# Optimization experiments

Measured on AMD Instinct MI355X. Metric: run time of the kernel, lower is better.

Reference implementation:

```python
"""Hybrid decoder block with parallel head groups (Hymba-style integration).

One layer: h = x + W_out [DiffAttn(q,k,v) ; MultiScalePool(u)], where q|k|v|u are column partitions of a
single combined projection of RMSNorm(x); then h = h + ConvGatedMLP(RMSNorm(h)); output = RMSNorm(h).
Inputs: x (BATCH, SEQ, D_MODEL) float32, positions (BATCH, SEQ) int32, per-layer weights stacked on a
leading DEPTH axis. Output: (BATCH, SEQ, D_MODEL). All mixers are causal.
"""
import math
import jax, jax.numpy as jnp
from jax import lax

D_MODEL = 4096
BATCH = 4
SEQ = 4096
DEPTH = 1

MIX_WIDTH = D_MODEL
ATTN_WIDTH = MIX_WIDTH // 2
POOL_WIDTH = MIX_WIDTH - ATTN_WIDTH
DIFF_HEAD_DIM = 128
N_DIFF_HEADS = ATTN_WIDTH // (2 * DIFF_HEAD_DIM)
V_HEAD_DIM = 2 * DIFF_HEAD_DIM
ROPE_DIM = DIFF_HEAD_DIM // 4
ROPE_THETA = 500000.0
Q_BLOCK = 128
SUBLN_EPS = 1e-5
POOL_WINDOWS = (2, 4, 8, 16)
N_POOL_GROUPS = len(POOL_WINDOWS)
POOL_GROUP_DIM = POOL_WIDTH // N_POOL_GROUPS
MAX_WINDOW = max(POOL_WINDOWS)
IN_WIDTH = 3 * ATTN_WIDTH + POOL_WIDTH
D_FF = ((8 * D_MODEL // 3 + 255) // 256) * 256
CONV_WIDTH = 3
NORM_EPS = 1e-5
POS_OFFSET_MAX = 1024


def rms_norm(x, g, eps):
    x32 = x.astype(jnp.float32)
    y = x32 * lax.rsqrt(jnp.mean(x32 * x32, axis=-1, keepdims=True) + eps)
    return (y * g.astype(jnp.float32)).astype(x.dtype)


def apply_partial_rope(t, cos, sin):
    half = ROPE_DIM // 2
    t32 = t[..., :ROPE_DIM].astype(jnp.float32)
    t1, t2 = t32[..., :half], t32[..., half:]
    rot = jnp.concatenate([t1 * cos - t2 * sin, t2 * cos + t1 * sin], axis=-1).astype(t.dtype)
    return jnp.concatenate([rot, t[..., ROPE_DIM:]], axis=-1)


def diff_attention(q, k, v, lam, subln_g, lambda_init):
    B, S = q.shape[0], q.shape[1]
    q = q * (DIFF_HEAD_DIM ** -0.5)
    outs = []
    for blk in range(S // Q_BLOCK):
        q0 = blk * Q_BLOCK
        kv_len = q0 + Q_BLOCK
        qb = q[:, q0:kv_len]
        kb = k[:, :kv_len]
        vb = v[:, :kv_len]
        s = jnp.einsum('bqhcd,bkhcd->bhcqk', qb, kb).astype(jnp.float32)
        q_idx = q0 + jnp.arange(Q_BLOCK)
        k_idx = jnp.arange(kv_len)
        mask = k_idx[None, :] <= q_idx[:, None]
        s = jnp.where(mask, s, -1e30)
        p = jax.nn.softmax(s, axis=-1)
        a = (p[:, :, 0] - lam * p[:, :, 1]).astype(v.dtype)
        outs.append(jnp.einsum('bhqk,bkhe->bqhe', a, vb))
    o = jnp.concatenate(outs, axis=1)
    o = rms_norm(o, subln_g, SUBLN_EPS) * (1.0 - lambda_init)
    return o.reshape(B, S, ATTN_WIDTH)


def multiscale_pool(u, w_pool, pool_scale):
    B, S, _ = u.shape
    u32 = u.astype(jnp.float32).reshape(B, S, N_POOL_GROUPS, POOL_GROUP_DIM)
    c = jnp.cumsum(u32, axis=1)
    c_pad = jnp.pad(c, ((0, 0), (MAX_WINDOW, 0), (0, 0), (0, 0)))
    counts_base = jnp.arange(1, S + 1)
    groups = []
    for g, w in enumerate(POOL_WINDOWS):
        lagged = c_pad[:, MAX_WINDOW - w:MAX_WINDOW - w + S, g]
        count = jnp.minimum(counts_base, w).astype(jnp.float32)
        mean = (c[:, :, g] - lagged) / count[None, :, None]
        groups.append(mean - u32[:, :, g])
    pooled = jnp.stack(groups, axis=2).astype(u.dtype)
    y = jnp.einsum('bsgc,gcd->bsgd', pooled, w_pool).reshape(B, S, POOL_WIDTH)
    return y * pool_scale


def setup_inputs(seed: int = 0) -> dict:
    key = jax.random.key(seed)
    ks = jax.random.split(key, 20)
    f32 = jnp.float32
    x = jax.random.normal(ks[0], (BATCH, SEQ, D_MODEL), f32)
    offsets = jax.random.randint(ks[1], (BATCH, 1), 0, POS_OFFSET_MAX, dtype=jnp.int32)
    positions = (offsets + jnp.arange(SEQ, dtype=jnp.int32)[None, :]).astype(jnp.int32)
    norm1_g = 1.0 + 0.02 * jax.random.normal(ks[2], (DEPTH, D_MODEL), f32)
    w_in = jax.random.normal(ks[3], (DEPTH, D_MODEL, IN_WIDTH), f32) * D_MODEL ** -0.5
    lambda_q1 = 0.1 * jax.random.normal(ks[4], (DEPTH, DIFF_HEAD_DIM), f32)
    lambda_k1 = 0.1 * jax.random.normal(ks[5], (DEPTH, DIFF_HEAD_DIM), f32)
    lambda_q2 = 0.1 * jax.random.normal(ks[6], (DEPTH, DIFF_HEAD_DIM), f32)
    lambda_k2 = 0.1 * jax.random.normal(ks[7], (DEPTH, DIFF_HEAD_DIM), f32)
    subln_g = 1.0 + 0.02 * jax.random.normal(ks[8], (DEPTH, V_HEAD_DIM), f32)
    w_pool = jax.random.normal(ks[9], (DEPTH, N_POOL_GROUPS, POOL_GROUP_DIM, POOL_GROUP_DIM), f32) * POOL_GROUP_DIM ** -0.5
    pool_scale = 1.0 + 0.02 * jax.random.normal(ks[10], (DEPTH, POOL_WIDTH), f32)
    w_out = jax.random.normal(ks[11], (DEPTH, MIX_WIDTH, D_MODEL), f32) * MIX_WIDTH ** -0.5
    norm2_g = 1.0 + 0.02 * jax.random.normal(ks[12], (DEPTH, D_MODEL), f32)
    w_gate = jax.random.normal(ks[13], (DEPTH, D_MODEL, D_FF), f32) * D_MODEL ** -0.5
    w_up = jax.random.normal(ks[14], (DEPTH, D_MODEL, D_FF), f32) * D_MODEL ** -0.5
    conv_w = jax.random.normal(ks[15], (DEPTH, CONV_WIDTH, D_FF), f32) * CONV_WIDTH ** -0.5
    conv_b = 0.01 * jax.random.normal(ks[16], (DEPTH, D_FF), f32)
    w_down = jax.random.normal(ks[17], (DEPTH, D_FF, D_MODEL), f32) * D_FF ** -0.5
    norm_f_g = 1.0 + 0.02 * jax.random.normal(ks[18], (D_MODEL,), f32)
    return {'x': x, 'positions': positions, 'norm1_g': norm1_g, 'w_in': w_in,
            'lambda_q1': lambda_q1, 'lambda_k1': lambda_k1, 'lambda_q2': lambda_q2, 'lambda_k2': lambda_k2,
            'subln_g': subln_g, 'w_pool': w_pool, 'pool_scale': pool_scale, 'w_out': w_out,
            'norm2_g': norm2_g, 'w_gate': w_gate, 'w_up': w_up, 'conv_w': conv_w, 'conv_b': conv_b,
            'w_down': w_down, 'norm_f_g': norm_f_g}


def reference(x, positions, norm1_g, w_in, lambda_q1, lambda_k1, lambda_q2, lambda_k2, subln_g,
              w_pool, pool_scale, w_out, norm2_g, w_gate, w_up, conv_w, conv_b, w_down, norm_f_g):
    B, S, _ = x.shape
    inv_freq = 1.0 / (ROPE_THETA ** (jnp.arange(0, ROPE_DIM, 2, dtype=jnp.float32) / ROPE_DIM))
    angles = positions.astype(jnp.float32)[..., None] * inv_freq
    cos = jnp.cos(angles)[:, :, None, None, :]
    sin = jnp.sin(angles)[:, :, None, None, :]
    h = x
    for l in range(DEPTH):
        lambda_init = 0.8 - 0.6 * math.exp(-0.3 * l)
        n = rms_norm(h, norm1_g[l], NORM_EPS)
        proj = n @ w_in[l]
        q, k, v, u = jnp.split(proj, [ATTN_WIDTH, 2 * ATTN_WIDTH, 3 * ATTN_WIDTH], axis=-1)
        q = apply_partial_rope(q.reshape(B, S, N_DIFF_HEADS, 2, DIFF_HEAD_DIM), cos, sin)
        k = apply_partial_rope(k.reshape(B, S, N_DIFF_HEADS, 2, DIFF_HEAD_DIM), cos, sin)
        v = v.reshape(B, S, N_DIFF_HEADS, V_HEAD_DIM)
        lam = (jnp.exp(jnp.sum(lambda_q1[l].astype(jnp.float32) * lambda_k1[l].astype(jnp.float32)))
               - jnp.exp(jnp.sum(lambda_q2[l].astype(jnp.float32) * lambda_k2[l].astype(jnp.float32)))
               + lambda_init)
        attn_out = diff_attention(q, k, v, lam, subln_g[l], lambda_init)
        pool_out = multiscale_pool(u, w_pool[l], pool_scale[l])
        h = h + jnp.concatenate([attn_out, pool_out], axis=-1) @ w_out[l]
        n2 = rms_norm(h, norm2_g[l], NORM_EPS)
        gate = n2 @ w_gate[l]
        up = n2 @ w_up[l]
        gp = jnp.pad(gate, ((0, 0), (CONV_WIDTH - 1, 0), (0, 0)))
        cw = conv_w[l]
        conv = conv_b[l] + cw[0] * gp[:, 0:S]
        for j in range(1, CONV_WIDTH):
            conv = conv + cw[j] * gp[:, j:j + S]
        h = h + (jax.nn.silu(conv) * up) @ w_down[l]
    return rms_norm(h, norm_f_g, NORM_EPS)
```

## Files before the change

### kernel.hip

```cpp
#include <hip/hip_runtime.h>
#include <hip/hip_bf16.h>
#include <hip/hip_cooperative_groups.h>
#include <cstdio>
#include <cstdint>
namespace pg8 { __device__ __forceinline__ int mk_tid() { int t = threadIdx.x; asm volatile("" : "+v"(t)); return t; } }
namespace pg8 {
#define PG8_LAS __attribute__((address_space(3)))
typedef unsigned short bf16_t;
typedef short bf16x8 __attribute__((ext_vector_type(8)));
typedef float f32x4 __attribute__((ext_vector_type(4)));
typedef unsigned u32x4 __attribute__((ext_vector_type(4)));
constexpr int BM = 256, BK = 64, HALF = 128, HTB = HALF * BK * 2  , STAGE_BYTES = 8 * HTB, NXCD = 8, WGM = 8;

__host__ __device__ __forceinline__ int lds_byte(int r, int c) { const int st = (r >> 4) * 2 + (c >> 5), rr = r & 15, cc = c & 31, ob = rr * 64 + cc * 2; return st * 1024 + (ob ^ (((ob >> 9) & 1) << 5)); }
__host__ __device__ __forceinline__ void stage_rc(int b, int& R, int& C) { const int st = b / 1024, sb = b % 1024, swz = sb ^ (((sb >> 9) & 1) << 5); R = (st >> 1) * 16 + swz / 64; C = (st & 1) * 32 + (swz % 64) / 2; }
__host__ __device__ __forceinline__ int perm32(int rho) { const int n = rho >> 4, i = rho & 15; return 8 * (i >> 2) + 4 * n + (i & 3); }

struct Unit { int pm, pn, ka; };
struct Gemm { const bf16_t* A; const bf16_t* Bt; int M, N, K, lda, ldb; };
struct StaticOrder {
    int nM, nN, nwg, G, c;
    __host__ __device__ void init(int M, int N, int G_, int c_) { nM = M / BM; nN = N / BM; nwg = nM * nN; G = G_; c = c_; }
    __host__ __device__ bool next(int i, Unit& u) const {
        const long L = (long)i * G + c; if (L >= nwg) return false;
// ... 322 lines not shown
#pragma unroll
    for (int r = 0; r < 16; ++r) rli[r] = __builtin_amdgcn_rcpf(li_l[crow(r, hi)]);
    TOut* Ow = cur.O + (size_t)(wid * QBLK) * PITCH;
#pragma unroll
    for (int r = 0; r < 16; ++r) { const int orow = crow(r, hi);
#pragma unroll
        for (int d0 = 0; d0 < 4; ++d0) { const float v = o[d0][r] * rli[r];
            if constexpr (same_t<TOut, float>::v) { Ow[(size_t)orow * PITCH + d0 * 32 + r32] = v; }
            else { const float vn = __shfl_xor(v, 1);
                   if ((r32 & 1) == 0) *(unsigned*)(Ow + (size_t)orow * PITCH + d0 * 32 + r32) = cvtpk(v, vn); } } }
    if constexpr (F32) {
#pragma unroll
        for (int d0 = 0; d0 < 8; ++d0) S.qr[d0] = pack8(S.tq[2 * d0], S.tq[2 * d0 + 1]); }
    __syncthreads();
#undef RESC
#undef KBASE
#undef ACT
#undef MASKT
#undef SEAM_K0
#undef HALF_STEP
}
#undef ROW
#undef VMW
#undef VMWN
#undef SLOAD_H
#undef SWRITE_HK
#undef SWRITE_HV
#undef SWRITE_H
#undef SLOAD_F
#undef SWRITE_KF
#undef SWRITE_VF

}

namespace cg = cooperative_groups;
#define LAS __attribute__((address_space(3)))
typedef unsigned short bf16;
typedef unsigned v4u __attribute__((ext_vector_type(4)));
typedef unsigned v2u __attribute__((ext_vector_type(2)));
typedef float f32x4 __attribute__((ext_vector_type(4)));

constexpr int NB = 4, SEQ = 4096, DM = 4096, M = NB * SEQ, AW = 2048, PW = 2048, INW = 8192, DFF = 11008, NHEAD = 8;
constexpr float NORM_EPS = 1e-5f, SUBLN_EPS = 1e-5f;
constexpr int NWAVES = 8, NTHREADS = 512;
constexpr int LDS_BYTES = 147456;

constexpr size_t MiB = 1u << 20;
constexpr size_t WS_SS1 = 0, WS_SS2 = 64 * 1024;
constexpr size_t WS_BAR = 128 * 1024, WS_BAR_BYTES = 16 * 1024;
constexpr size_t WS_COS = 1 * MiB, WS_SIN = 2 * MiB;
constexpr size_t WS_WGATE = 4 * MiB;
constexpr size_t WS_WUP = 90 * MiB;
constexpr size_t WS_HB = 176 * MiB;
constexpr size_t WS_GATE = 304 * MiB;
constexpr size_t WS_HID = 648 * MiB;
constexpr size_t WS_WIN = 304 * MiB, WS_WOUT = 368 * MiB, WS_WPOOL = 400 * MiB;
constexpr size_t WS_N1 = 402 * MiB;
constexpr size_t WS_Q = 530 * MiB, WS_K = 594 * MiB, WS_V = 658 * MiB, WS_U = 722 * MiB;
constexpr size_t WS_POOLED = 786 * MiB, WS_O0 = 850 * MiB, WS_O1 = 914 * MiB;
constexpr size_t WS_END = 992 * MiB;
static_assert(WS_WGATE + (size_t)DFF * DM * 2 <= WS_WUP && WS_WUP + (size_t)DFF * DM * 2 <= WS_HB && WS_HB + (size_t)65 * 256 * DM * 2 <= WS_WOUT, "ws map 1");
static_assert(WS_GATE + (size_t)M * DFF * 2 <= WS_HID && WS_HID + (size_t)M * DFF * 2 <= WS_END, "ws map 2");
static_assert(WS_O1 + (size_t)M * 2048 * 2 <= WS_END && WS_WIN + (size_t)INW * DM * 2 <= WS_WOUT && WS_WOUT + (size_t)DM * DM * 2 <= WS_WPOOL && WS_WPOOL + 2 * MiB <= WS_N1, "ws map 3");

__device__ __forceinline__ float bf2f(unsigned short b) { return __uint_as_float((unsigned)b << 16); }
__device__ __forceinline__ float bflo(unsigned w) { return __uint_as_float(w << 16); }
__device__ __forceinline__ float bfhi(unsigned w) { return __uint_as_float(w & 0xffff0000u); }
__device__ __forceinline__ unsigned pk2(float lo, float hi) { return pg8::cvt_pk_bf16(lo, hi); }
__device__ __forceinline__ size_t blk_off(int row, int col, int ld) { return ((size_t)(row >> 4) * (ld >> 5) + (col >> 5)) * 512 + (row & 15) * 32 + (col & 31); }
__device__ __forceinline__ int hb_row(int t) { return t + 2 + 2 * (t / 254); }
__device__ __forceinline__ float wave_sum(float v) {
#pragma unroll
    for (int o = 1; o < 64; o <<= 1) v += __shfl_xor(v, o);
    return v;
}

namespace pg8 {
struct EpiQKVU {
    static constexpr bool PERM = true, AFTER_DRAIN = false, HALO = false, HB2 = false, ABLK = false;
    bf16_t* O; const float* cosT; const float* sinT;
    __device__ __forceinline__ void operator()(const f32x4 (&acc)[2][2][4][2], const Unit& u, int wr, int wc, int fr, int fq) const {
        const int t = u.pn >> 3;
        bf16_t* base = O + (size_t)t * ((size_t)M * 2048);
        const int row0 = u.pm * BM + wr * 64 + fr;
        const bool ev = (fr & 1) == 0;
        const int cst = (u.pn & 7) * BM + wc * 64 + 8 * fq + (ev ? 0 : 32);
        const bool rope = (t < 2) && ((wc & 1) == 0);
        const float sgn = (fq < 2) ? -1.f : 1.f;
#pragma unroll
        for (int ai = 0; ai < 2; ++ai) {
            f32x4 c0[4], c1[4], s0[4], s1[4];
            if (rope) {
#pragma unroll
                for (int m = 0; m < 4; ++m) { const size_t ro = (size_t)(row0 + ai * HALF + m * 16) * 16 + 8 * (fq & 1);
                    c0[m] = *(const f32x4*)(cosT + ro); c1[m] = *(const f32x4*)(cosT + ro + 4); s0[m] = *(const f32x4*)(sinT + ro); s1[m] = *(const f32x4*)(sinT + ro + 4); }
                asm volatile("" ::: "memory");
            }
#pragma unroll
            for (int m = 0; m < 4; ++m) {
                const int rowE = (row0 + ai * HALF + m * 16) & ~1;
                f32x4 v00 = acc[ai][0][m][0], v01 = acc[ai][0][m][1];
                const f32x4 v10 = acc[ai][1][m][0], v11 = acc[ai][1][m][1];
                if (rope) {
                    f32x4 p0, p1;
#pragma unroll
                    for (int j = 0; j < 4; ++j) { p0[j] = __shfl_xor(v00[j], 32); p1[j] = __shfl_xor(v01[j], 32); }
                    v00 = v00 * c0[m] + p0 * (s0[m] * sgn); v01 = v01 * c1[m] + p1 * (s1[m] * sgn);
                }
                u32x4 w0, w1;
                w0.x = cvt_pk_bf16(v00[0], v00[1]); w0.y = cvt_pk_bf16(v00[2], v00[3]); w0.z = cvt_pk_bf16(v01[0], v01[1]); w0.w = cvt_pk_bf16(v01[2], v01[3]);
                w1.x = cvt_pk_bf16(v10[0], v10[1]); w1.y = cvt_pk_bf16(v10[2], v10[3]); w1.z = cvt_pk_bf16(v11[0], v11[1]); w1.w = cvt_pk_bf16(v11[2], v11[3]);
                u32x4 rcv;
#pragma unroll
                for (int j = 0; j < 4; ++j) { const unsigned snd = ev ? w1[j] : w0[j]; rcv[j] = (unsigned)__shfl_xor((int)snd, 1); }
                u32x4 d1, d2;
#pragma unroll
                for (int j = 0; j < 4; ++j) { d1[j] = ev ? w0[j] : rcv[j]; d2[j] = ev ? rcv[j] : w1[j]; }
                *(u32x4*)(base + (size_t)rowE * 2048 + cst) = d1;
                *(u32x4*)(base + (size_t)(rowE + 1) * 2048 + cst) = d2;
            }
            asm volatile("" ::: "memory");
        }
    }
};
__device__ __forceinline__ float rs_of(float ss) { return __builtin_amdgcn_rsqf(ss * (1.0f / DM) + NORM_EPS); }
template <bool HAS_CS, bool HAS_SS> struct EpiScaleBf16 {
    static constexpr bool PERM = true, AFTER_DRAIN = false, HALO = false, HB2 = false, ABLK = false;
    bf16_t* O; int ldc, coff; const float* cscale; const float* ss;
    __device__ __forceinline__ void operator()(const f32x4 (&acc)[2][2][4][2], const Unit& u, int wr, int wc, int fr, int fq) const {
        const int row0 = u.pm * BM + wr * 64 + fr, col0 = u.pn * BM + wc * 32 + 8 * fq;
        float rs[2][4]; f32x4 cs[2][2];
#pragma unroll
        for (int ai = 0; ai < 2; ++ai)
#pragma unroll
            for (int m = 0; m < 4; ++m) rs[ai][m] = HAS_SS ? ss[row0 + ai * HALF + m * 16] : 1.f;
#pragma unroll
        for (int bj = 0; bj < 2; ++bj)
#pragma unroll
            for (int n = 0; n < 2; ++n) cs[bj][n] = HAS_CS ? *(const f32x4*)(cscale + col0 + bj * HALF + 4 * n) : (f32x4){1.f, 1.f, 1.f, 1.f};
#pragma unroll
        for (int ai = 0; ai < 2; ++ai)
#pragma unroll
            for (int m = 0; m < 4; ++m) {
                const int row = row0 + ai * HALF + m * 16;
                const float r = HAS_SS ? rs_of(rs[ai][m]) : 1.f;
#pragma unroll
                for (int bj = 0; bj < 2; ++bj) {
                    f32x4 v0 = acc[ai][bj][m][0], v1 = acc[ai][bj][m][1];
                    if (HAS_CS) { v0 = v0 * cs[bj][0]; v1 = v1 * cs[bj][1]; }
                    if (HAS_SS) { v0 = v0 * r; v1 = v1 * r; }
                    u32x4 w; w.x = cvt_pk_bf16(v0[0], v0[1]); w.y = cvt_pk_bf16(v0[2], v0[3]); w.z = cvt_pk_bf16(v1[0], v1[1]); w.w = cvt_pk_bf16(v1[2], v1[3]);
                    *(u32x4*)(O + (size_t)row * ldc + coff + col0 + bj * HALF) = w;
                }
            }
    }
};
template <bool HB> struct EpiResid {
    static constexpr bool PERM = false, AFTER_DRAIN = false, HALO = false, HB2 = false, ABLK = false;
    const float* base; float* out; bf16_t* hb; float* ss;
    __device__ __forceinline__ void operator()(const f32x4 (&acc)[2][2][4][2], const Unit& u, int wr, int wc, int fr, int fq) const {
        const int row0 = u.pm * BM + wr * 64 + fr, col0 = u.pn * BM + wc * 32 + 4 * fq;
#pragma unroll
        for (int ai = 0; ai < 2; ++ai) {
            f32x4 b[4][2][2];
#pragma unroll
            for (int m = 0; m < 4; ++m)
#pragma unroll
                for (int bj = 0; bj < 2; ++bj)
#pragma unroll
                    for (int n = 0; n < 2; ++n) b[m][bj][n] = *(const f32x4*)(base + (size_t)(row0 + ai * HALF + m * 16) * DM + col0 + bj * HALF + n * 16);
            asm volatile("" ::: "memory");
#pragma unroll
            for (int m = 0; m < 4; ++m) {
                const int row = row0 + ai * HALF + m * 16; const size_t off = (size_t)row * DM + col0; float s = 0.f;
#pragma unroll
                for (int bj = 0; bj < 2; ++bj)
#pragma unroll
                    for (int n = 0; n < 2; ++n) {
                        const f32x4 h = b[m][bj][n] + acc[ai][bj][m][n];
                        *(f32x4*)(out + off + bj * HALF + n * 16) = h;
                        s += (h[0] * h[0] + h[1] * h[1]) + (h[2] * h[2] + h[3] * h[3]);
                        if (HB) { v2u w; w.x = cvt_pk_bf16(h[0], h[1]); w.y = cvt_pk_bf16(h[2], h[3]); *(v2u*)(hb + off + bj * HALF + n * 16) = w; }
                    }
                s += __shfl_xor(s, 16); s += __shfl_xor(s, 32);
                if (fq == 0) atomicAdd(ss + row, s);
            }
            asm volatile("" ::: "memory");
        }
    }
};
template <bool FIRST> struct EpiResidBf {
    static constexpr bool PERM = true, AFTER_DRAIN = false, HALO = false, HB2 = false, ABLK = !FIRST;
    const float* x; bf16_t* hb; float* ss;
    __device__ __forceinline__ void operator()(const f32x4 (&acc)[2][2][4][2], const Unit& u, int wr, int wc, int fr, int fq) const {
        const int row0 = u.pm * BM + wr * 64 + fr, col0 = u.pn * BM + wc * 32 + 8 * fq;
#pragma unroll
        for (int ai = 0; ai < 2; ++ai) {
            f32x4 bx0[4][2], bx1[4][2]; u32x4 bh[4][2];
#pragma unroll
            for (int m = 0; m < 4; ++m)
#pragma unroll
                for (int bj = 0; bj < 2; ++bj) { const int tk = row0 + ai * HALF + m * 16; const size_t off = (size_t)tk * DM + col0 + bj * HALF;
                    if (FIRST) { bx0[m][bj] = *(const f32x4*)(x + off); bx1[m][bj] = *(const f32x4*)(x + off + 4); }
                    else bh[m][bj] = *(const u32x4*)(hb + blk_off(hb_row(tk), col0 + bj * HALF, DM)); }
// ... 43 lines not shown
                u32x4 g0[4], g1[4], g2[4];
#pragma unroll
                for (int m = mb; m < mb + 2; ++m) {
                    const int row = row0 + ai * HALF + m * 16, t = row & (SEQ - 1);
                    const bf16_t* gp = G + (size_t)row * DFF + col;
                    g0[m] = *(const u32x4*)gp;
                    g1[m] = *(const u32x4*)(gp - (t >= 1 ? DFF : 0));
                    g2[m] = *(const u32x4*)(gp - (t >= 2 ? 2 * DFF : 0));
                    if (t < 1) g1[m] = (u32x4){0u, 0u, 0u, 0u};
                    if (t < 2) g2[m] = (u32x4){0u, 0u, 0u, 0u};
                }
                asm volatile("" ::: "memory");
#pragma unroll
                for (int m = mb; m < mb + 2; ++m) {
                    const int row = row0 + ai * HALF + m * 16;
                    const float r = rs_of(rs[ai][m]);
                    float up[8]; { const f32x4 a0 = acc[ai][bj][m][0] * r, a1 = acc[ai][bj][m][1] * r; up[0] = a0[0]; up[1] = a0[1]; up[2] = a0[2]; up[3] = a0[3]; up[4] = a1[0]; up[5] = a1[1]; up[6] = a1[2]; up[7] = a1[3]; }
                    float hv[8];
#pragma unroll
                    for (int j = 0; j < 8; ++j) {
                        const unsigned a = g0[m][j >> 1], b = g1[m][j >> 1], c = g2[m][j >> 1];
                        const float x0 = (j & 1) ? __uint_as_float(a & 0xffff0000u) : __uint_as_float(a << 16);
                        const float x1 = (j & 1) ? __uint_as_float(b & 0xffff0000u) : __uint_as_float(b << 16);
                        const float x2 = (j & 1) ? __uint_as_float(c & 0xffff0000u) : __uint_as_float(c << 16);
                        const float cv = bb[j] + w0[j] * x2 + w1[j] * x1 + w2[j] * x0;
                        const float sg = __builtin_amdgcn_rcpf(1.0f + __expf(-cv));
                        hv[j] = cv * sg * up[j];
                    }
                    u32x4 w; w.x = cvt_pk_bf16(hv[0], hv[1]); w.y = cvt_pk_bf16(hv[2], hv[3]); w.z = cvt_pk_bf16(hv[4], hv[5]); w.w = cvt_pk_bf16(hv[6], hv[7]);
                    *(u32x4*)(H + (size_t)row * DFF + col) = w;
                }
                asm volatile("" ::: "memory");
            }
        }
    }
};
__device__ __forceinline__ float dpp_ror1(float v) { return __builtin_bit_cast(float, __builtin_amdgcn_update_dpp(0, __builtin_bit_cast(int, v), 0x121, 0xF, 0xF, false)); }
__device__ __forceinline__ float dpp_ror2(float v) { return __builtin_bit_cast(float, __builtin_amdgcn_update_dpp(0, __builtin_bit_cast(int, v), 0x122, 0xF, 0xF, false)); }
struct EpiGateUp {
    static constexpr bool PERM = true, AFTER_DRAIN = false, HALO = true, HB2 = true, ABLK = false;
    bf16_t* H; const float* cw; const float* cb; const float* ss; LAS float* X;
    __device__ __forceinline__ void operator()(const f32x4 (&acc)[2][2][4][2], const Unit& u, int wr, int wc, int fr, int fq) const {
        const int T0 = 254 * u.pm - 2, tokb = T0 + wr * 128 + fr, col = u.pn * 128 + wc * 32 + 8 * fq;
        float r[8];
#pragma unroll
        for (int k = 0; k < 8; ++k) { int tc = tokb + 16 * k; tc = tc < 0 ? 0 : (tc > M - 1 ? M - 1 : tc); r[k] = ss[tc]; }
        float w0[8], w1[8], w2[8], bb[8];
#pragma unroll
        for (int q = 0; q < 2; ++q) { const f32x4 a = *(const f32x4*)(cw + col + 4 * q), b = *(const f32x4*)(cw + DFF + col + 4 * q), c = *(const f32x4*)(cw + 2 * DFF + col + 4 * q), d = *(const f32x4*)(cb + col + 4 * q);
#pragma unroll
            for (int j = 0; j < 4; ++j) { w0[4 * q + j] = a[j]; w1[4 * q + j] = b[j]; w2[4 * q + j] = c[j]; bb[4 * q + j] = d[j]; } }
        LAS float* xw = X + wc * 64 + 8 * fq;
        if (wr == 0 && fr >= 14) { const float rr = rs_of(r[7]);
#pragma unroll
            for (int n = 0; n < 2; ++n)
#pragma unroll
                for (int j = 0; j < 4; ++j) xw[(fr - 14) * 32 + 4 * n + j] = acc[1][0][3][n][j] * rr; }
        asm volatile("s_waitcnt lgkmcnt(0)" ::: "memory"); __builtin_amdgcn_s_barrier(); asm volatile("" ::: "memory");
        float s1p[8], s2p[8];
#pragma unroll
        for (int j = 0; j < 8; ++j) { const float pa = (wr == 1) ? xw[j] : 0.f, pb = (wr == 1) ? xw[32 + j] : 0.f; s1p[j] = pb; s2p[j] = (fr == 0) ? pa : pb; }
#pragma unroll
        for (int k = 0; k < 8; ++k) { const int ai = k >> 2, m = k & 3;
            const float rr = rs_of(r[k]); const int tok = tokb + 16 * k, t = tok & (SEQ - 1);
            float gv[8], hv[8];
#pragma unroll
            for (int j = 0; j < 8; ++j) gv[j] = acc[ai][0][m][j >> 2][j & 3] * rr;
            const bool seqstart = __any(t < 2);
#pragma unroll
            for (int j = 0; j < 8; ++j) {
                const float s1 = dpp_ror1(gv[j]), s2 = dpp_ror2(gv[j]);
                float x1 = (fr == 0) ? s1p[j] : s1, x2 = (fr < 2) ? s2p[j] : s2;
                s1p[j] = s1; s2p[j] = s2;
                if (seqstart) { if (t < 1) x1 = 0.f; if (t < 2) x2 = 0.f; }
                const float cv = __builtin_fmaf(w2[j], gv[j], __builtin_fmaf(w1[j], x1, __builtin_fmaf(w0[j], x2, bb[j])));
                const float e = __builtin_amdgcn_exp2f(cv * -1.4426950408889634f);
                hv[j] = cv * __builtin_amdgcn_rcpf(1.0f + e) * (acc[ai][1][m][j >> 2][j & 3] * rr);
            }
            if (tok >= T0 + 2 && tok < M) { u32x4 w; w.x = cvt_pk_bf16(hv[0], hv[1]); w.y = cvt_pk_bf16(hv[2], hv[3]); w.z = cvt_pk_bf16(hv[4], hv[5]); w.w = cvt_pk_bf16(hv[6], hv[7]);
                *(u32x4*)(H + blk_off(tok, col, DFF)) = w; }
        }
    }
};
struct PoolOrder {
    int G, c;
    __device__ bool next(int i, Unit& u) const { const int L = i * G + c; if (L >= 512) return false; u.pm = L & 63; u.pn = L >> 6; u.ka = (u.pn >> 1) * 512 * 2; return true; }
    __device__ __forceinline__ void a_ready(const Unit&) const {}
    __device__ __forceinline__ void done(const Unit&) const {}
};
}

template <bool ILV = false, bool ADJW = false> __device__ __forceinline__ void transpose_item(const float* W, int N, const float* gk, bf16* WT, int ldt, int row_off, int item, int lane) {
    const int nblk = N / 64, kb = item / nblk, nb = item % nblk, k0 = 64 * kb + 8 * (lane >> 3), n0 = 64 * nb + 4 * (lane & 7);
    f32x4 v[2][8];
#pragma unroll
    for (int h = 0; h < 2; ++h)
#pragma unroll
        for (int j = 0; j < 8; ++j) v[h][j] = *(const f32x4*)(W + (size_t)(k0 + j) * N + n0 + 32 * h);
    if (gk) { const f32x4 g0 = *(const f32x4*)(gk + k0), g1 = *(const f32x4*)(gk + k0 + 4);
#pragma unroll
        for (int h = 0; h < 2; ++h)
#pragma unroll
            for (int j = 0; j < 4; ++j) { v[h][j] = v[h][j] * g0[j]; v[h][4 + j] = v[h][4 + j] * g1[j]; } }
#pragma unroll
    for (int h = 0; h < 2; ++h)
#pragma unroll
        for (int i = 0; i < 4; ++i) {
            v4u o; o.x = pk2(v[h][0][i], v[h][1][i]); o.y = pk2(v[h][2][i], v[h][3][i]); o.z = pk2(v[h][4][i], v[h][5][i]); o.w = pk2(v[h][6][i], v[h][7][i]);
            const int n = n0 + 32 * h + i, nrow = ILV ? (((n >> 7) << 8) + (n & 127) + row_off) : (row_off + n);
            const int c32 = nrow & 31, inv32 = ((((c32 >> 2) & 1) << 4) | ((c32 >> 3) << 2) | (c32 & 3));
            const int srow = ADJW ? ((nrow & ~255) + (((nrow >> 5) & 1) << 7) + (((nrow >> 6) & 3) << 5) + inv32) : ((nrow & ~31) + inv32);
            *(v4u*)(WT + ((size_t)(srow >> 4) * (ldt >> 5) + (k0 >> 5)) * 512 + (srow & 15) * 32 + (k0 & 31)) = o; }
}

__device__ __forceinline__ attn::BlockRef<attn::bf16, attn::bf16> attn_ref(int idx, int bx, int G, const bf16* Qb, const bf16* Kb, const bf16* Vb, bf16* O0, bf16* O1) {
    using ABf = attn::bf16;
    const int i = idx >> 1, pass = idx & 1; const int L = bx + G * i, xcd = L & 7, k = L >> 3;
    const int gi = xcd * 8 + (k >> 4), r = k & 15, vh = r >> 3, y = r & 7;
    const int b = gi >> 4, h = (gi >> 1) & 7, c = gi & 1; const int qb = pass ? 15 - y : y;
    attn::BlockRef<ABf, ABf> br;
    br.Q = (const ABf*)Qb + ((size_t)b * SEQ + (size_t)qb * 256) * 2048 + (h * 2 + c) * 128;
    br.K = (const ABf*)Kb + ((size_t)b * SEQ) * 2048 + (h * 2 + c) * 128;
    br.V = (const ABf*)Vb + ((size_t)b * SEQ) * 2048 + h * 256 + vh * 128;
    br.O = (ABf*)(c ? O1 : O0) + ((size_t)b * SEQ + (size_t)qb * 256) * 2048 + h * 256 + vh * 128;
    br.P0 = qb * 256; return br;
}

#define XB_TMO      128
#define XB_XCNT(j)  (256  + 64 * (j))
#define XB_XSUB(j)  (1280 + 64 * (j))
#define XB_XGEN(j)  (2304 + 64 * (j))
#define XB_TOP      3328
#define XB_TOPGEN   3392
#define XCD_BAR_WORDS 3456
#define XB_SPIN_CAP (1u << 18)

__device__ __forceinline__ unsigned xb_ld(unsigned* p)              { return __hip_atomic_load(p, __ATOMIC_RELAXED, __HIP_MEMORY_SCOPE_AGENT); }
__device__ __forceinline__ unsigned xb_add(unsigned* p, unsigned v) { return __hip_atomic_fetch_add(p, v, __ATOMIC_RELAXED, __HIP_MEMORY_SCOPE_AGENT); }
__device__ __forceinline__ unsigned xb_xcc_id() { return (unsigned)__builtin_amdgcn_s_getreg((3 << 11) | 20) & 0xFu; }
#define XB_SPIN(cond, bar) do { unsigned _sp = 0; while (cond) { __builtin_amdgcn_s_sleep(1); \
    if ((++_sp & 255u) == 0u) { if (xb_ld(&(bar)[XB_TMO])) break; if (_sp > XB_SPIN_CAP) { atomicAdd(&(bar)[XB_TMO], 1u); break; } } } } while (0)

struct XcdBarrier {
    unsigned* bar; unsigned x;
    volatile LAS unsigned* st;
};

__device__ __forceinline__ XcdBarrier xcd_barrier_post(unsigned* bar, volatile LAS unsigned* st) {
    XcdBarrier b; b.bar = bar; b.x = xb_xcc_id(); b.st = st;
    if (threadIdx.x == 0) (void)xb_add(&bar[XB_XCNT(b.x)], 1u);
    return b;
}
__device__ __forceinline__ void xcd_barrier_complete(unsigned* bar, unsigned x, unsigned& nloc, unsigned& nx) {
    const unsigned G = gridDim.x * gridDim.y * gridDim.z;
    unsigned sum, cnt, mine, sp = 0u;
    for (;;) {
        sum = 0u; cnt = 0u; mine = 0u;
#pragma unroll
        for (unsigned j = 0; j < 16; ++j) { const unsigned c = xb_ld(&bar[XB_XCNT(j)]); sum += c; cnt += (c > 0u) ? 1u : 0u; mine = (j == x) ? c : mine; }
        if (sum == G) break;
        __builtin_amdgcn_s_sleep(1);
        if ((++sp & 255u) == 0u) { if (xb_ld(&bar[XB_TMO])) break; if (sp > XB_SPIN_CAP) { atomicAdd(&bar[XB_TMO], 1u); break; } }
    }
    nloc = mine > 0u ? mine : 1u; nx = cnt > 0u ? cnt : 1u;
}

__device__ __forceinline__ void xcd_barrier(const XcdBarrier& b) {
    asm volatile("s_waitcnt vmcnt(0)" ::: "memory");
    __syncthreads();
    if (threadIdx.x == 0) {
        unsigned* bar = b.bar;
        __builtin_amdgcn_s_waitcnt(0);
        unsigned nloc = b.st[0], nx = b.st[1];
        if (nloc == 0u) { xcd_barrier_complete(bar, b.x, nloc, nx); b.st[0] = nloc; b.st[1] = nx; }
        const unsigned old = xb_add(&bar[XB_XSUB(b.x)], 1u);
        const unsigned gen = old / nloc;
        if (old + 1u == (gen + 1u) * nloc) {
            __builtin_amdgcn_fence(__ATOMIC_RELEASE, "agent");
            asm volatile("s_waitcnt vmcnt(0)" ::: "memory");
            const unsigned og = xb_add(&bar[XB_TOP], 1u);
            const unsigned tg = og / nx;
            if (og + 1u == (tg + 1u) * nx) xb_add(&bar[XB_TOPGEN], 1u);
            else XB_SPIN(xb_ld(&bar[XB_TOPGEN]) == tg, bar);
            __builtin_amdgcn_fence(__ATOMIC_ACQUIRE, "agent");
            xb_add(&bar[XB_XGEN(b.x)], 1u);
            asm volatile("s_waitcnt vmcnt(0)" ::: "memory");
        } else {
            XB_SPIN(xb_ld(&bar[XB_XGEN(b.x)]) == gen, bar);
            __builtin_amdgcn_fence(__ATOMIC_ACQUIRE, "agent");
            asm volatile("s_waitcnt vmcnt(0)" ::: "memory");
        }
    }
    __syncthreads();
}

struct Args { const float* in[19]; float* out; unsigned char* ws; };

__global__ void __launch_bounds__(NTHREADS, 2) mk_fwd(Args a) {
    extern __shared__ __attribute__((aligned(16))) unsigned char lds[];
    cg::grid_group grid = cg::this_grid();
    LAS unsigned char* ldsl = (LAS unsigned char*)lds;
    const int G = gridDim.x, bx = blockIdx.x;
    const int vcu = (G % 8 == 0) ? (bx % 8) * (G / 8) + bx / 8 : bx;
    const int NGW = G * NWAVES, NGT = NGW * 64;
#define THREAD_IDS() const int tid = pg8::mk_tid(), lane = tid & 63, wave = __builtin_amdgcn_readfirstlane(tid >> 6), gw = vcu * NWAVES + wave, gt = gw * 64 + lane; (void)gt; LAS float* scr = (LAS float*)(ldsl + wave * 16384); (void)scr
    unsigned char* ws = a.ws;
    volatile LAS unsigned* bar_st = (volatile LAS unsigned*)(ldsl + 131072 + 512);
    if (threadIdx.x < 2) bar_st[threadIdx.x] = 0u;
    __syncthreads();
    const XcdBarrier bar = xcd_barrier_post((unsigned*)(ws + WS_BAR), bar_st);
    const float* x = a.in[0]; const int* positions = (const int*)a.in[1]; const float* norm1_g = a.in[2]; const float* w_in = a.in[3];
    const float* lq1 = a.in[4]; const float* lk1 = a.in[5]; const float* lq2 = a.in[6]; const float* lk2 = a.in[7];
    const float* subln_g = a.in[8]; const float* w_pool = a.in[9]; const float* pool_scale = a.in[10]; const float* w_out = a.in[11];
    const float* norm2_g = a.in[12]; const float* w_gate = a.in[13]; const float* w_up = a.in[14]; const float* conv_w = a.in[15];
    const float* conv_b = a.in[16]; const float* w_down = a.in[17]; const float* norm_f_g = a.in[18];
    float* out = a.out;
    float* SS1 = (float*)(ws + WS_SS1); float* SS2 = (float*)(ws + WS_SS2); float* COS = (float*)(ws + WS_COS); float* SIN = (float*)(ws + WS_SIN);
    bf16* Wgate_t = (bf16*)(ws + WS_WGATE); bf16* Wup_t = (bf16*)(ws + WS_WUP); bf16* Wdown_t = (bf16*)out;
    bf16* HB = (bf16*)(ws + WS_HB); bf16* GATE = (bf16*)(ws + WS_GATE); bf16* HID = (bf16*)(ws + WS_HID);
    bf16* Win_t = (bf16*)(ws + WS_WIN); bf16* Wout_t = (bf16*)(ws + WS_WOUT); bf16* Wpool_t = (bf16*)(ws + WS_WPOOL);
    bf16* N1 = (bf16*)(ws + WS_N1); bf16* MIX = (bf16*)(ws + WS_N1);
    bf16* Qb = (bf16*)(ws + WS_Q); bf16* Kb = (bf16*)(ws + WS_K); bf16* Vb = (bf16*)(ws + WS_V); bf16* Ub = (bf16*)(ws + WS_U);
    bf16* POOLED = (bf16*)(ws + WS_POOLED); bf16* O0 = (bf16*)(ws + WS_O0); bf16* O1 = (bf16*)(ws + WS_O1);

    {
        THREAD_IDS();
        constexpr int I_IN = (DM / 64) * (INW / 64), I_OUT = (DM / 64) * (DM / 64), I_G = (DM / 64) * (DFF / 64), I_P = 4 * (512 / 64) * (512 / 64);
        constexpr int I_D = (DFF / 64) * (DM / 64);
        constexpr int NITEMS = I_IN + I_OUT + 2 * I_G + I_D + I_P;
        for (int it = gw; it < NITEMS; it += NGW) {
            int r = it;
            if (r < I_IN) { transpose_item<false, true>(w_in, INW, nullptr, Win_t, DM, 0, r, lane); continue; } r -= I_IN;
            if (r < I_OUT) { transpose_item(w_out, DM, nullptr, Wout_t, DM, 0, r, lane); continue; } r -= I_OUT;
            if (r < I_G) { transpose_item<true>(w_gate, DFF, norm2_g, Wgate_t, DM, 0, r, lane); continue; } r -= I_G;
            if (r < I_G) { transpose_item<true>(w_up, DFF, norm2_g, Wgate_t, DM, 128, r, lane); continue; } r -= I_G;
            if (r < I_D) { transpose_item(w_down, DM, nullptr, Wdown_t, DFF, 0, r, lane); continue; } r -= I_D;
            { const int g = r / (I_P / 4), rr = r % (I_P / 4); transpose_item(w_pool + (size_t)g * 512 * 512, 512, nullptr, Wpool_t, 512, g * 512, rr, lane); }
        }
        for (int m = gw; m < M; m += NGW) {
            const f32x4* xr = (const f32x4*)(x + (size_t)m * DM) + lane;
            f32x4 v[16]; float s = 0.f;
#pragma unroll
            for (int j = 0; j < 16; ++j) { v[j] = xr[64 * j]; s += (v[j].x * v[j].x + v[j].y * v[j].y) + (v[j].z * v[j].z + v[j].w * v[j].w); }
            const float rinv = 1.0f / sqrtf(wave_sum(s) * (1.0f / DM) + NORM_EPS);
            v2u* o8 = (v2u*)(N1 + (size_t)m * DM) + lane;
#pragma unroll
            for (int j = 0; j < 16; ++j) { const f32x4 g = ((const f32x4*)norm1_g)[lane + 64 * j]; v2u w; w.x = pk2(v[j].x * rinv * g.x, v[j].y * rinv * g.y); w.y = pk2(v[j].z * rinv * g.z, v[j].w * rinv * g.w); o8[64 * j] = w; }
        }
        for (int idx = gt; idx < M * 16; idx += NGT) {
            const int m = idx >> 4, i = idx & 15;
            const float inv = exp2f(-(float)i * (18.931568569324174f / 16.0f));
            const float ang = (float)positions[m] * inv;
            COS[idx] = cosf(ang); SIN[idx] = sinf(ang);
        }
        for (int idx = gt; idx < M; idx += NGT) { SS1[idx] = 0.f; SS2[idx] = 0.f; }
    }
    if (a.ws == nullptr) grid.sync();
    xcd_barrier(bar);

    {
        pg8::Gemm g{N1, Win_t, M, INW, DM, DM, DM}; pg8::StaticOrder S; S.init(M, INW, G, bx);
        pg8::EpiQKVU E{Qb, COS, SIN};
        pg8::gemm_phase<pg8::EpiQKVU, pg8::StaticOrder, true, true>(ldsl, g, S, E);
    }
    xcd_barrier(bar);

    {
        THREAD_IDS();
        for (int task = gt; task < (M / 32) * 256; task += NGT) {
            const int ct = task & 255, rc = task >> 8, c0 = ct * 8, m0 = rc * 32, t0 = m0 & (SEQ - 1);
            const int w = 2 << (ct >> 6);
            float sum[8];
#pragma unroll
            for (int j = 0; j < 8; ++j) sum[j] = 0.f;
            for (int i = 1; i < w; ++i) {
                if (t0 - i >= 0) { const v4u q = *(const v4u*)(Ub + (size_t)(m0 - i) * 2048 + c0);
#pragma unroll
                    for (int j = 0; j < 4; ++j) { sum[2 * j] += bflo(q[j]); sum[2 * j + 1] += bfhi(q[j]); } }
            }
            for (int r = 0; r < 32; ++r) {
                const int t = t0 + r; const v4u q = *(const v4u*)(Ub + (size_t)(m0 + r) * 2048 + c0);
                float cur[8];
#pragma unroll
                for (int j = 0; j < 4; ++j) { cur[2 * j] = bflo(q[j]); cur[2 * j + 1] = bfhi(q[j]); }
#pragma unroll
                for (int j = 0; j < 8; ++j) sum[j] += cur[j];
                const float ic = 1.0f / (float)((t + 1 < w) ? (t + 1) : w);
                v4u pw;
#pragma unroll
                for (int j = 0; j < 4; ++j) pw[j] = pk2(sum[2 * j] * ic - cur[2 * j], sum[2 * j + 1] * ic - cur[2 * j + 1]);
                *(v4u*)(POOLED + (size_t)(m0 + r) * 2048 + c0) = pw;
                if (t - w + 1 >= 0) { const v4u o = *(const v4u*)(Ub + (size_t)(m0 + r - w + 1) * 2048 + c0);
#pragma unroll
                    for (int j = 0; j < 4; ++j) { sum[2 * j] -= bflo(o[j]); sum[2 * j + 1] -= bfhi(o[j]); } }
            }
        }
        __syncthreads();
        if (bx < 1024) {
            using ABf = attn::bf16; typedef attn::BlockRef<ABf, ABf> BR;
            const int nblk = 2 * ((1024 - bx + G - 1) / G);
            attn::Seam<ABf> S;
            BR cur = attn_ref(0, bx, G, Qb, Kb, Vb, O0, O1);
            attn::causal_swa_prime<ABf, ABf>(cur, SEQ, (char*)lds, S);
            for (int idx = 0; idx < nblk; ++idx) {
                const BR nxt = (idx == nblk - 1) ? cur : attn_ref(idx + 1, bx, G, Qb, Kb, Vb, O0, O1);
                attn::causal_swa_block<ABf, ABf>(cur, nxt, SEQ, SEQ, (char*)lds, S);
                cur = nxt;
            }
        }
    }
    xcd_barrier(bar);

    {
        {
            pg8::Gemm g{POOLED, Wpool_t, M, PW, 512, 2048, 512}; pg8::PoolOrder S{G, bx};
            pg8::EpiScaleBf16<true, false> E{MIX, DM, AW, pool_scale, nullptr};
            pg8::gemm_phase<pg8::EpiScaleBf16<true, false>, pg8::PoolOrder, true, true>(ldsl, g, S, E);
        }
        THREAD_IDS();
        float lam;
        { const float s1 = wave_sum(lq1[lane] * lk1[lane] + lq1[lane + 64] * lk1[lane + 64]), s2 = wave_sum(lq2[lane] * lk2[lane] + lq2[lane + 64] * lk2[lane + 64]);
          lam = expf(s1) - expf(s2) + 0.2f; }
        const int l32 = lane & 31, e0 = l32 * 8;
        float sg[8];
#pragma unroll
        for (int j = 0; j < 8; ++j) sg[j] = subln_g[e0 + j] * 0.8f;
        for (int p = gw * 2 + (lane >> 5); p < M * NHEAD; p += NGW * 2) {
            const int m = p >> 3, h = p & 7; const size_t off = (size_t)m * 2048 + h * 256 + e0;
            const v4u a0 = *(const v4u*)(O0 + off), a1 = *(const v4u*)(O1 + off);
            float d[8]; float ssq = 0.f;
#pragma unroll
            for (int j = 0; j < 4; ++j) { d[2 * j] = bflo(a0[j]) - lam * bflo(a1[j]); d[2 * j + 1] = bfhi(a0[j]) - lam * bfhi(a1[j]); ssq += d[2 * j] * d[2 * j] + d[2 * j + 1] * d[2 * j + 1]; }
#pragma unroll
            for (int o = 1; o < 32; o <<= 1) ssq += __shfl_xor(ssq, o);
            const float rinv = 1.0f / sqrtf(ssq * (1.0f / 256.0f) + SUBLN_EPS);
            v4u w;
#pragma unroll
            for (int j = 0; j < 4; ++j) w[j] = pk2(d[2 * j] * rinv * sg[2 * j], d[2 * j + 1] * rinv * sg[2 * j + 1]);
            *(v4u*)(MIX + (size_t)m * DM + h * 256 + e0) = w;
        }
    }
    xcd_barrier(bar);

    {
        pg8::Gemm g{MIX, Wout_t, M, DM, DM, DM, DM}; pg8::StaticOrder S; S.init(M, DM, G, bx);
        pg8::EpiResidBf<true> E{x, HB, SS1};
        pg8::gemm_phase<pg8::EpiResidBf<true>, pg8::StaticOrder, true, true>(ldsl, g, S, E);
    }
    xcd_barrier(bar);

    {
        pg8::Gemm g{HB, Wgate_t, 65 * 256, 2 * DFF, DM, DM, DM}; pg8::StaticOrder S; S.init(65 * 256, 2 * DFF, G, bx);
        pg8::EpiGateUp E{HID, conv_w, conv_b, SS1, (LAS float*)(ldsl + 131072 + 1024)};
        pg8::gemm_phase<pg8::EpiGateUp, pg8::StaticOrder, true, true>(ldsl, g, S, E);
    }
    xcd_barrier(bar);

    {
        pg8::Gemm g{HID, Wdown_t, M, DM, DFF, DFF, DFF}; pg8::StaticOrder S; S.init(M, DM, G, bx);
        pg8::EpiResidBf<false> E{nullptr, HB, SS2};
        pg8::gemm_phase<pg8::EpiResidBf<false>, pg8::StaticOrder, true, true>(ldsl, g, S, E);
    }
    xcd_barrier(bar);

    { THREAD_IDS();
    for (int m = gw; m < M; m += NGW) {
        const int hrw = hb_row(m); f32x4* orow = (f32x4*)(out + (size_t)m * DM) + 2 * lane;
        const float rinv = 1.0f / sqrtf(SS2[m] * (1.0f / DM) + NORM_EPS);
        v4u q[8];
#pragma unroll
        for (int j = 0; j < 8; ++j) q[j] = *(const v4u*)(HB + blk_off(hrw, 8 * (lane + 64 * j), DM));
#pragma unroll
        for (int j = 0; j < 8; ++j) { const f32x4 g0 = ((const f32x4*)norm_f_g)[2 * lane + 128 * j], g1 = ((const f32x4*)norm_f_g)[2 * lane + 128 * j + 1];
            orow[128 * j] = (f32x4){bflo(q[j].x), bfhi(q[j].x), bflo(q[j].y), bfhi(q[j].y)} * rinv * g0;
            orow[128 * j + 1] = (f32x4){bflo(q[j].z), bfhi(q[j].z), bflo(q[j].w), bfhi(q[j].w)} * rinv * g1; }
    } }
}

extern "C" void kernel_launch(void* const* d_in, const int* in_sizes, int n_in, void* d_out, int out_size, void* d_ws, size_t ws_size, hipStream_t stream) {
    static int grid = 0;
    if (grid == 0) {
        if (n_in != 19 || out_size != M * DM || ws_size < WS_END) { fprintf(stderr, "kernel_launch: unexpected shapes n_in %d out %d ws %zu\n", n_in, out_size, ws_size); grid = -1; return; }
        int dev = 0, cus = 0, per_cu = 0;
        (void)hipGetDevice(&dev);
        (void)hipDeviceGetAttribute(&cus, hipDeviceAttributeMultiprocessorCount, dev);
        if (hipFuncSetAttribute((const void*)mk_fwd, hipFuncAttributeMaxDynamicSharedMemorySize, LDS_BYTES) != hipSuccess) { fprintf(stderr, "kernel_launch: hipFuncSetAttribute failed\n"); grid = -1; return; }
        if (hipOccupancyMaxActiveBlocksPerMultiprocessor(&per_cu, (const void*)mk_fwd, NTHREADS, LDS_BYTES) != hipSuccess || per_cu < 1) { fprintf(stderr, "kernel_launch: occupancy query says %d\n", per_cu); per_cu = 1; }
        (void)hipGetLastError();
        grid = cus * per_cu;
        fprintf(stderr, "kernel_launch: grid %d (cus %d x %d)\n", grid, cus, per_cu);
    }
    if (grid < 0) return;
    if (hipMemsetAsync((char*)d_ws + WS_BAR, 0, WS_BAR_BYTES, stream) != hipSuccess) { fprintf(stderr, "kernel_launch: memset of the barrier words failed\n"); return; }
    Args a{};
    for (int i = 0; i < 19; ++i) a.in[i] = (const float*)d_in[i];
    a.out = (float*)d_out; a.ws = (unsigned char*)d_ws;
    void* args[] = {&a};
    hipError_t e = hipLaunchCooperativeKernel((const void*)mk_fwd, dim3(grid), dim3(NTHREADS), args, LDS_BYTES, stream);
    if (e != hipSuccess) fprintf(stderr, "kernel_launch: cooperative launch failed: %s (grid %d)\n", hipGetErrorString(e), grid);
}
```

Before: 6.128 ms.

## Simplify QKVU epilogue layout and add XCD-aware tile order for gate/up GEMM

The QKV/U projection epilogue drops the lane-pair shuffle and the permuted weight row layout (ADJW). It now writes each accumulator fragment directly to its natural columns, with rope applied only on the first column-wave, and the w_in transpose is changed to match. A new MergedOrder tile scheduler for the gate/up GEMM groups 8 row-tiles per XCD so weight tiles are shared through that XCD's L2, and it handles the extra 65th row-tile separately. The aim is fewer cross-lane shuffles in the epilogue and better L2 reuse in the largest GEMM. The cost is narrower, possibly less coalesced stores and changed load balance.

```diff
diff --git a/kernel.hip b/kernel.hip
--- a/kernel.hip
+++ b/kernel.hip
@@ -428,44 +428,46 @@
     __device__ __forceinline__ void operator()(const f32x4 (&acc)[2][2][4][2], const Unit& u, int wr, int wc, int fr, int fq) const {
         const int t = u.pn >> 3;
         bf16_t* base = O + (size_t)t * ((size_t)M * 2048);
-        const int row0 = u.pm * BM + wr * 64 + fr;
-        const bool ev = (fr & 1) == 0;
-        const int cst = (u.pn & 7) * BM + wc * 64 + 8 * fq + (ev ? 0 : 32);
-        const bool rope = (t < 2) && ((wc & 1) == 0);
+        const int row0 = u.pm * BM + wr * 64 + fr, col0 = (u.pn & 7) * BM + wc * 32 + 8 * fq;
+        const bool rope = (t < 2) && (wc == 0);
         const float sgn = (fq < 2) ? -1.f : 1.f;
-#pragma unroll
-        for (int ai = 0; ai < 2; ++ai) {
-            f32x4 c0[4], c1[4], s0[4], s1[4];
-            if (rope) {
+        if (rope) {
+#pragma unroll
+            for (int ai = 0; ai < 2; ++ai) {
+                f32x4 c0[4], c1[4], s0[4], s1[4];
 #pragma unroll
                 for (int m = 0; m < 4; ++m) { const size_t ro = (size_t)(row0 + ai * HALF + m * 16) * 16 + 8 * (fq & 1);
                     c0[m] = *(const f32x4*)(cosT + ro); c1[m] = *(const f32x4*)(cosT + ro + 4); s0[m] = *(const f32x4*)(sinT + ro); s1[m] = *(const f32x4*)(sinT + ro + 4); }
                 asm volatile("" ::: "memory");
+#pragma unroll
+                for (int m = 0; m < 4; ++m) {
+                    bf16_t* rowp = base + (size_t)(row0 + ai * HALF + m * 16) * 2048 + col0;
+                    const f32x4 sa = s0[m] * sgn, sb = s1[m] * sgn;
+#pragma unroll
+                    for (int bj = 0; bj < 2; ++bj) {
+                        f32x4 v0 = acc[ai][bj][m][0], v1 = acc[ai][bj][m][1], p0, p1;
+#pragma unroll
+                        for (int j = 0; j < 4; ++j) { p0[j] = __shfl_xor(v0[j], 32); p1[j] = __shfl_xor(v1[j], 32); }
+                        v0 = v0 * c0[m] + p0 * sa; v1 = v1 * c1[m] + p1 * sb;
+                        u32x4 w; w.x = cvt_pk_bf16(v0[0], v0[1]); w.y = cvt_pk_bf16(v0[2], v0[3]); w.z = cvt_pk_bf16(v1[0], v1[1]); w.w = cvt_pk_bf16(v1[2], v1[3]);
+                        *(u32x4*)(rowp + bj * HALF) = w;
+                    }
+                }
+                asm volatile("" ::: "memory");
             }
-#pragma unroll
-            for (int m = 0; m < 4; ++m) {
-                const int rowE = (row0 + ai * HALF + m * 16) & ~1;
-                f32x4 v00 = acc[ai][0][m][0], v01 = acc[ai][0][m][1];
-                const f32x4 v10 = acc[ai][1][m][0], v11 = acc[ai][1][m][1];
-                if (rope) {
-                    f32x4 p0, p1;
-#pragma unroll
-                    for (int j = 0; j < 4; ++j) { p0[j] = __shfl_xor(v00[j], 32); p1[j] = __shfl_xor(v01[j], 32); }
-                    v00 = v00 * c0[m] + p0 * (s0[m] * sgn); v01 = v01 * c1[m] + p1 * (s1[m] * sgn);
+        } else {
+#pragma unroll
+            for (int ai = 0; ai < 2; ++ai)
+#pragma unroll
+                for (int m = 0; m < 4; ++m) {
+                    bf16_t* rowp = base + (size_t)(row0 + ai * HALF + m * 16) * 2048 + col0;
+#pragma unroll
+                    for (int bj = 0; bj < 2; ++bj) {
+                        const f32x4 v0 = acc[ai][bj][m][0], v1 = acc[ai][bj][m][1];
+                        u32x4 w; w.x = cvt_pk_bf16(v0[0], v0[1]); w.y = cvt_pk_bf16(v0[2], v0[3]); w.z = cvt_pk_bf16(v1[0], v1[1]); w.w = cvt_pk_bf16(v1[2], v1[3]);
+                        *(u32x4*)(rowp + bj * HALF) = w;
+                    }
                 }
-                u32x4 w0, w1;
-                w0.x = cvt_pk_bf16(v00[0], v00[1]); w0.y = cvt_pk_bf16(v00[2], v00[3]); w0.z = cvt_pk_bf16(v01[0], v01[1]); w0.w = cvt_pk_bf16(v01[2], v01[3]);
-                w1.x = cvt_pk_bf16(v10[0], v10[1]); w1.y = cvt_pk_bf16(v10[2], v10[3]); w1.z = cvt_pk_bf16(v11[0], v11[1]); w1.w = cvt_pk_bf16(v11[2], v11[3]);
-                u32x4 rcv;
-#pragma unroll
-                for (int j = 0; j < 4; ++j) { const unsigned snd = ev ? w1[j] : w0[j]; rcv[j] = (unsigned)__shfl_xor((int)snd, 1); }
-                u32x4 d1, d2;
-#pragma unroll
-                for (int j = 0; j < 4; ++j) { d1[j] = ev ? w0[j] : rcv[j]; d2[j] = ev ? rcv[j] : w1[j]; }
-                *(u32x4*)(base + (size_t)rowE * 2048 + cst) = d1;
-                *(u32x4*)(base + (size_t)(rowE + 1) * 2048 + cst) = d2;
-            }
-            asm volatile("" ::: "memory");
         }
     }
 };
@@ -675,6 +677,19 @@
         }
     }
 };
+struct MergedOrder {
+    int G, c;
+    __device__ bool next(int i, Unit& u) const {
+        u.ka = 0;
+        if (G & 7) { const int L = i * G + c; if (L >= 65 * 86) return false; u.pm = L % 65; u.pn = L / 65; return true; }
+        const int xcd = c & 7, slot = i * (G >> 3) + (c >> 3);
+        if (slot < 688) { u.pm = 8 * xcd + (slot & 7); u.pn = slot >> 3; return true; }
+        const int e = (slot - 688) * 8 + xcd; if (e >= 86) return false;
+        u.pm = 64; u.pn = e; return true;
+    }
+    __device__ __forceinline__ void a_ready(const Unit&) const {}
+    __device__ __forceinline__ void done(const Unit&) const {}
+};
 struct PoolOrder {
     int G, c;
     __device__ bool next(int i, Unit& u) const { const int L = i * G + c; if (L >= 512) return false; u.pm = L & 63; u.pn = L >> 6; u.ka = (u.pn >> 1) * 512 * 2; return true; }
@@ -683,7 +698,7 @@
 };
 }
 
-template <bool ILV = false, bool ADJW = false> __device__ __forceinline__ void transpose_item(const float* W, int N, const float* gk, bf16* WT, int ldt, int row_off, int item, int lane) {
+template <bool ILV = false> __device__ __forceinline__ void transpose_item(const float* W, int N, const float* gk, bf16* WT, int ldt, int row_off, int item, int lane) {
     const int nblk = N / 64, kb = item / nblk, nb = item % nblk, k0 = 64 * kb + 8 * (lane >> 3), n0 = 64 * nb + 4 * (lane & 7);
     f32x4 v[2][8];
 #pragma unroll
@@ -701,8 +716,7 @@
         for (int i = 0; i < 4; ++i) {
             v4u o; o.x = pk2(v[h][0][i], v[h][1][i]); o.y = pk2(v[h][2][i], v[h][3][i]); o.z = pk2(v[h][4][i], v[h][5][i]); o.w = pk2(v[h][6][i], v[h][7][i]);
             const int n = n0 + 32 * h + i, nrow = ILV ? (((n >> 7) << 8) + (n & 127) + row_off) : (row_off + n);
-            const int c32 = nrow & 31, inv32 = ((((c32 >> 2) & 1) << 4) | ((c32 >> 3) << 2) | (c32 & 3));
-            const int srow = ADJW ? ((nrow & ~255) + (((nrow >> 5) & 1) << 7) + (((nrow >> 6) & 3) << 5) + inv32) : ((nrow & ~31) + inv32);
+            const int c32 = nrow & 31, srow = (nrow & ~31) + ((((c32 >> 2) & 1) << 4) | ((c32 >> 3) << 2) | (c32 & 3));
             *(v4u*)(WT + ((size_t)(srow >> 4) * (ldt >> 5) + (k0 >> 5)) * 512 + (srow & 15) * 32 + (k0 & 31)) = o; }
 }
 
@@ -823,7 +837,7 @@
         constexpr int NITEMS = I_IN + I_OUT + 2 * I_G + I_D + I_P;
         for (int it = gw; it < NITEMS; it += NGW) {
             int r = it;
-            if (r < I_IN) { transpose_item<false, true>(w_in, INW, nullptr, Win_t, DM, 0, r, lane); continue; } r -= I_IN;
+            if (r < I_IN) { transpose_item(w_in, INW, nullptr, Win_t, DM, 0, r, lane); continue; } r -= I_IN;
             if (r < I_OUT) { transpose_item(w_out, DM, nullptr, Wout_t, DM, 0, r, lane); continue; } r -= I_OUT;
             if (r < I_G) { transpose_item<true>(w_gate, DFF, norm2_g, Wgate_t, DM, 0, r, lane); continue; } r -= I_G;
             if (r < I_G) { transpose_item<true>(w_up, DFF, norm2_g, Wgate_t, DM, 128, r, lane); continue; } r -= I_G;
@@ -943,9 +957,9 @@
     xcd_barrier(bar);
 
     {
-        pg8::Gemm g{HB, Wgate_t, 65 * 256, 2 * DFF, DM, DM, DM}; pg8::StaticOrder S; S.init(65 * 256, 2 * DFF, G, bx);
+        pg8::Gemm g{HB, Wgate_t, 65 * 256, 2 * DFF, DM, DM, DM}; pg8::MergedOrder S{G, bx};
         pg8::EpiGateUp E{HID, conv_w, conv_b, SS1, (LAS float*)(ldsl + 131072 + 1024)};
-        pg8::gemm_phase<pg8::EpiGateUp, pg8::StaticOrder, true, true>(ldsl, g, S, E);
+        pg8::gemm_phase<pg8::EpiGateUp, pg8::MergedOrder, true, true>(ldsl, g, S, E);
     }
     xcd_barrier(bar);
 
```

Result: no change. 6.099 ms (-0.5%).
